# Kernel optimization log

Measured on AMD Instinct MI355X. Metric: run time of the kernel, lower is better.

Reference implementation:

```python
"""Hybrid decoder trunk: DEPTH layers, each a macaron block
  x += 1/2 * SwiGLU_1(RMSNorm(x))
  x += W_out( g_pool * P_pool(PoolMixer) + g_attn * P_attn(SWA-GQA with sinks) )   [parallel gated branches on one RMSNorm(x)]
  x += 1/2 * SwiGLU_2(RMSNorm(x))
Input x: (BATCH, SEQ, D_MODEL) float32. Output: (BATCH, SEQ, D_MODEL).
All token mixing is causal (position t reads positions <= t).
"""
import jax, jax.numpy as jnp
from jax import lax

D_MODEL = 1024
BATCH = 8
SEQ = 8192
DEPTH = 4

POOL_WINDOWS = (2, 4, 8, 16)
POOL_GROUPS = len(POOL_WINDOWS)
POOL_GROUP_DIM = D_MODEL // 8
POOL_DIM = POOL_GROUPS * POOL_GROUP_DIM
POOL_WMAX = max(POOL_WINDOWS)
HEAD_DIM = 64
N_Q_HEADS = D_MODEL // 128
N_KV_HEADS = 2
GQA_GROUP = N_Q_HEADS // N_KV_HEADS
ATTN_DIM = N_Q_HEADS * HEAD_DIM
KV_DIM = N_KV_HEADS * HEAD_DIM
WINDOW = 128
BLOCK = 128
ROPE_THETA = 500000.0
ROT_DIM = HEAD_DIM // 4
N_BRANCHES = 2
IN_DIM = POOL_DIM + ATTN_DIM + 2 * KV_DIM + N_BRANCHES * D_MODEL
D_FF = 2816
EPS = 1e-6


def rmsnorm(x, g):
    xf = x.astype(jnp.float32)
    y = xf * lax.rsqrt(jnp.mean(xf * xf, axis=-1, keepdims=True) + EPS)
    return (y * g.astype(jnp.float32)).astype(x.dtype)


def swiglu(h, w_gu, w_down):
    g, u = jnp.split(h @ w_gu, 2, axis=-1)
    return (jax.nn.silu(g) * u) @ w_down


def pool_mixer(u, w_grp, scale):
    """u: (B,S,POOL_DIM). Group g: trailing mean over POOL_WINDOWS[g] positions
    (average over available positions near the start) minus the token, then a
    per-group linear map and a per-channel scale."""
    B, S, _ = u.shape
    uf = u.astype(jnp.float32)
    c = jnp.cumsum(uf, axis=1)
    c_pad = jnp.pad(c, ((0, 0), (POOL_WMAX, 0), (0, 0)))
    t = jnp.arange(S)
    outs = []
    for g, w in enumerate(POOL_WINDOWS):
        lo, hi = g * POOL_GROUP_DIM, (g + 1) * POOL_GROUP_DIM
        win_sum = c[:, :, lo:hi] - c_pad[:, POOL_WMAX - w:POOL_WMAX - w + S, lo:hi]
        count = jnp.minimum(t + 1, w).astype(jnp.float32)[None, :, None]
        outs.append(win_sum / count - uf[:, :, lo:hi])
    d = jnp.stack(outs, axis=2).astype(u.dtype)
    y = jnp.einsum('bsgc,gcd->bsgd', d, w_grp).reshape(B, S, POOL_DIM)
    return y * scale


def partial_rope(x, cos, sin):
    """x: (B,S,H,HEAD_DIM); cos/sin: (S, ROT_DIM//2). Rotates first ROT_DIM dims."""
    half = ROT_DIM // 2
    x1 = x[..., :half].astype(jnp.float32)
    x2 = x[..., half:ROT_DIM].astype(jnp.float32)
    c = cos[None, :, None, :]
    s = sin[None, :, None, :]
    rot = jnp.concatenate([x1 * c - x2 * s, x2 * c + x1 * s], axis=-1).astype(x.dtype)
    return jnp.concatenate([rot, x[..., ROT_DIM:]], axis=-1)


def swa_sink_attention(q, k, v, sinks):
    """q: (B,S,Hq,hd); k,v: (B,S,Hkv,hd); sinks: (Hq,). Banded causal window
    attention: query block n reads key blocks n-1 and n; per-head sink logit
    joins the softmax denominator. Returns (B,S,ATTN_DIM)."""
    B, S = q.shape[0], q.shape[1]
    nb = S // BLOCK
    qb = q.reshape(B, nb, BLOCK, N_KV_HEADS, GQA_GROUP, HEAD_DIM)

    def with_prev(t):
        tb = t.reshape(B, nb, BLOCK, N_KV_HEADS, HEAD_DIM)
        prev = jnp.pad(tb[:, :-1], ((0, 0), (1, 0), (0, 0), (0, 0), (0, 0)))
        return jnp.concatenate([prev, tb], axis=2)

    kb, vb = with_prev(k), with_prev(v)
    s = jnp.einsum('bnqhgd,bnkhd->bnhgqk', qb, kb).astype(jnp.float32) * (HEAD_DIM ** -0.5)
    qi = jnp.arange(BLOCK)[:, None]
    ki = jnp.arange(2 * BLOCK)[None, :]
    diff = qi + BLOCK - ki
    band = (diff >= 0) & (diff < WINDOW)
    valid = (jnp.arange(nb)[:, None, None] > 0) | (ki[None] >= BLOCK)
    mask = band[None] & valid
    s = jnp.where(mask[None, :, None, None], s, -jnp.inf)
    sink = sinks.astype(jnp.float32).reshape(1, 1, N_KV_HEADS, GQA_GROUP, 1, 1)
    m = jnp.maximum(jnp.max(s, axis=-1, keepdims=True), sink)
    p = jnp.exp(s - m)
    denom = jnp.sum(p, axis=-1, keepdims=True) + jnp.exp(sink - m)
    p = (p / denom).astype(v.dtype)
    o = jnp.einsum('bnhgqk,bnkhd->bnqhgd', p, vb)
    return o.reshape(B, S, ATTN_DIM)


def setup_inputs(seed: int = 0) -> dict:
    key = jax.random.key(seed)
    ks = jax.random.split(key, 17)
    f32 = jnp.float32

    def w(k, shape, fan_in):
        return jax.random.normal(k, shape, f32) * (fan_in ** -0.5)

    def gain(k, shape):
        return 1.0 + 0.05 * jax.random.normal(k, shape, f32)

    L = DEPTH
    return {
        "x": jax.random.normal(ks[0], (BATCH, SEQ, D_MODEL), f32),
        "ln_ffn1": gain(ks[1], (L, D_MODEL)),
        "w_ffn1_gu": w(ks[2], (L, D_MODEL, 2 * D_FF), D_MODEL),
        "w_ffn1_down": w(ks[3], (L, D_FF, D_MODEL), D_FF),
        "ln_mix": gain(ks[4], (L, D_MODEL)),
        "w_in": w(ks[5], (L, D_MODEL, IN_DIM), D_MODEL),
        "pool_w": w(ks[6], (L, POOL_GROUPS, POOL_GROUP_DIM, POOL_GROUP_DIM), POOL_GROUP_DIM),
        "pool_scale": 1.0 + 0.1 * jax.random.normal(ks[7], (L, POOL_DIM), f32),
        "w_pool_branch": w(ks[8], (L, POOL_DIM, D_MODEL), POOL_DIM),
        "q_norm": gain(ks[9], (L, HEAD_DIM)),
        "k_norm": gain(ks[10], (L, HEAD_DIM)),
        "sinks": 0.5 * jax.random.normal(ks[11], (L, N_Q_HEADS), f32),
        "w_attn_branch": w(ks[12], (L, ATTN_DIM, D_MODEL), ATTN_DIM),
        "w_out": w(ks[13], (L, D_MODEL, D_MODEL), D_MODEL),
        "ln_ffn2": gain(ks[14], (L, D_MODEL)),
        "w_ffn2_gu": w(ks[15], (L, D_MODEL, 2 * D_FF), D_MODEL),
        "w_ffn2_down": w(ks[16], (L, D_FF, D_MODEL), D_FF),
    }


def reference(x, ln_ffn1, w_ffn1_gu, w_ffn1_down, ln_mix, w_in, pool_w, pool_scale,
              w_pool_branch, q_norm, k_norm, sinks, w_attn_branch, w_out,
              ln_ffn2, w_ffn2_gu, w_ffn2_down):
    B, S, _ = x.shape
    pos = jnp.arange(S, dtype=jnp.float32)
    inv_freq = ROPE_THETA ** (-jnp.arange(0, ROT_DIM, 2, dtype=jnp.float32) / ROT_DIM)
    ang = pos[:, None] * inv_freq[None, :]
    cos, sin = jnp.cos(ang), jnp.sin(ang)
    splits = [POOL_DIM, POOL_DIM + ATTN_DIM, POOL_DIM + ATTN_DIM + KV_DIM,
              POOL_DIM + ATTN_DIM + 2 * KV_DIM]

    for l in range(DEPTH):
        x = x + 0.5 * swiglu(rmsnorm(x, ln_ffn1[l]), w_ffn1_gu[l], w_ffn1_down[l])

        h = rmsnorm(x, ln_mix[l])
        z = h @ w_in[l]
        u_pool, q, k, v, gate_logits = jnp.split(z, splits, axis=-1)

        a = pool_mixer(u_pool, pool_w[l], pool_scale[l]) @ w_pool_branch[l]

        q = rmsnorm(q.reshape(B, S, N_Q_HEADS, HEAD_DIM), q_norm[l])
        k = rmsnorm(k.reshape(B, S, N_KV_HEADS, HEAD_DIM), k_norm[l])
        v = v.reshape(B, S, N_KV_HEADS, HEAD_DIM)
        q = partial_rope(q, cos, sin)
        k = partial_rope(k, cos, sin)
        b = swa_sink_attention(q, k, v, sinks[l]) @ w_attn_branch[l]

        g_pool, g_attn = jnp.split(jax.nn.sigmoid(gate_logits), N_BRANCHES, axis=-1)
        x = x + (g_pool * a + g_attn * b) @ w_out[l]

        x = x + 0.5 * swiglu(rmsnorm(x, ln_ffn2[l]), w_ffn2_gu[l], w_ffn2_down[l])
    return x
```

## Files before the change

kernel.hip:

```cpp
#include <hip/hip_runtime.h>
#include <hip/hip_cooperative_groups.h>
#include <cstdio>
#include <cstdint>
namespace cg = cooperative_groups;

namespace pg8 {
#define PG8_LAS __attribute__((address_space(3)))
typedef unsigned short bf16_t;
typedef short bf16x8 __attribute__((ext_vector_type(8)));
typedef float f32x4 __attribute__((ext_vector_type(4)));
typedef unsigned u32x4 __attribute__((ext_vector_type(4)));
typedef unsigned u32x2 __attribute__((ext_vector_type(2)));
constexpr int BM = 256, BK = 64, HALF = 128, HTB = HALF * BK * 2, STAGE_BYTES = 8 * HTB, NXCD = 8, WGM = 8;

__host__ __device__ __forceinline__ int lds_byte(int r, int c) { const int st = (r >> 4) * 2 + (c >> 5), rr = r & 15, cc = c & 31, ob = rr * 64 + cc * 2; return st * 1024 + (ob ^ (((ob >> 9) & 1) << 5)); }
__host__ __device__ __forceinline__ void stage_rc(int b, int& R, int& C) { const int st = b / 1024, sb = b % 1024, swz = sb ^ (((sb >> 9) & 1) << 5); R = (st >> 1) * 16 + swz / 64; C = (st & 1) * 32 + (swz % 64) / 2; }
__host__ __device__ __forceinline__ int perm32(int rho) { const int n = rho >> 4, i = rho & 15; return 8 * (i >> 2) + 4 * n + (i & 3); }

struct Unit { int pm, pn; };
struct Gemm { const bf16_t* A; const bf16_t* Bt; int M, N, K; };

struct StaticOrder {
    int nM, nN, nwg, G, c;
    __host__ __device__ void init(int M, int N, int G_, int c_) { nM = M / BM; nN = N / BM; nwg = nM * nN; G = G_; c = c_; }
    __host__ __device__ bool next(int i, Unit& u) const {
        const long L = (long)i * G + c; if (L >= nwg) return false;
        int wgid = (int)L; { const int q = nwg / NXCD, r = nwg % NXCD, xcd = wgid % NXCD, off = wgid / NXCD; wgid = (xcd < r ? xcd * (q + 1) : r * (q + 1) + (xcd - r) * q) + off; }
        const int nig = WGM * nN, gid = wgid / nig, fm = gid * WGM, gsz = (nM - fm) < WGM ? (nM - fm) : WGM;
        u.pm = fm + ((wgid % nig) % gsz); u.pn = (wgid % nig) / gsz; return true;
    }
};

__device__ __forceinline__ unsigned cvt_pk_bf16(float lo, float hi) { unsigned r; asm volatile("v_cvt_pk_bf16_f32 %0, %1, %2" : "=v"(r) : "v"(lo), "v"(hi)); return r; }

template <class Epi, bool ALIGN_EPI>
__device__ __forceinline__ void gemm_phase(PG8_LAS unsigned char* lds, const Gemm g, const StaticOrder& S, const Epi& E) {
    int tid = threadIdx.x; asm volatile("" : "+v"(tid));
    const int wid = __builtin_amdgcn_readfirstlane(tid >> 6), lane = tid & 63, wr = wid >> 2, wc = wid & 3, fr = lane & 15, fq = lane >> 4;
    const int K = g.K, nt = K / BK;
    unsigned voffA[2], voffB[2];
#pragma unroll
    for (int i = 0; i < 2; ++i) { int R, C; stage_rc(tid * 16 + i * 8192, R, C); const int Rb = (R & ~31) + perm32(R & 31);
        voffA[i] = (unsigned)(R * K + C) * 2u; voffB[i] = (unsigned)(Rb * K + C) * 2u; }
    const size_t kstep = (size_t)(BK * 2);
    const size_t hstep = (size_t)HALF * K * 2;
    const size_t tstep = 2 * hstep;
    const unsigned ldsw = (unsigned)wid * 1024u;
    const int aoff = lds_byte(wr * 64 + fr, fq * 8), boff = lds_byte(wc * 32 + fr, fq * 8);
#define PG8_SA(b, h) (((b) * 2 + (h)) * HTB)
#define PG8_SB(b, h) ((4 + (b) * 2 + (h)) * HTB)
#define PG8_STAGE(bufoff, gbase, voff) do { _Pragma("unroll") for (int _i = 0; _i < 2; ++_i) \
        __builtin_amdgcn_global_load_lds((const unsigned*)((const char*)(gbase) + (voff)[_i]), (PG8_LAS unsigned*)(lds + (bufoff) + ldsw + _i * 8192), 16, 0, 0); } while (0)
#define PG8_LDA(dst, b, h) do { _Pragma("unroll") for (int m = 0; m < 4; ++m) _Pragma("unroll") for (int k = 0; k < 2; ++k) dst[m][k] = *(const PG8_LAS bf16x8*)(lds + PG8_SA(b, h) + aoff + m * 2048 + k * 1024); } while (0)
#define PG8_LDB(dst, b, h) do { _Pragma("unroll") for (int n = 0; n < 2; ++n) _Pragma("unroll") for (int k = 0; k < 2; ++k) dst[n][k] = *(const PG8_LAS bf16x8*)(lds + PG8_SB(b, h) + boff + n * 2048 + k * 1024); } while (0)
#define PG8_MMA(ai, bj, At, Bt) do { __builtin_amdgcn_s_setprio(1); _Pragma("unroll") for (int m = 0; m < 4; ++m) _Pragma("unroll") for (int n = 0; n < 2; ++n) _Pragma("unroll") for (int k = 0; k < 2; ++k) \
        acc[ai][bj][m][n] = __builtin_amdgcn_mfma_f32_16x16x32_bf16(Bt[n][k], At[m][k], acc[ai][bj][m][n], 0, 0, 0); __builtin_amdgcn_s_setprio(0); } while (0)
#define PG8_WAIT_V(n) asm volatile("s_waitcnt vmcnt(" #n ")" ::: "memory")
#define PG8_WAIT_L(n) asm volatile("s_waitcnt lgkmcnt(" #n ")" ::: "memory")
#define PG8_BAR __builtin_amdgcn_s_barrier()
#define PG8_SCHED __builtin_amdgcn_sched_barrier(0)
    Unit cur, nxt; int ui = 0;
    if (!S.next(0, cur)) return;
    f32x4 acc[2][2][4][2];
#pragma unroll
    for (int a = 0; a < 2; ++a)
#pragma unroll
        for (int b = 0; b < 2; ++b)
#pragma unroll
            for (int m = 0; m < 4; ++m)
#pragma unroll
                for (int n = 0; n < 2; ++n) acc[a][b][m][n] = (f32x4){0.f, 0.f, 0.f, 0.f};
    bf16x8 At[4][2], B0[2][2], B1[2][2];
    typedef float f32x2 __attribute__((ext_vector_type(2)));
    f32x2 rsp = (f32x2){0.f, 0.f};
    PG8_LAS float* rsbuf = (PG8_LAS float*)(lds + STAGE_BYTES + 1024);
    const char* cA = (const char*)g.A + (size_t)cur.pm * tstep; const char* cB = (const char*)g.Bt + (size_t)cur.pn * tstep;
    PG8_STAGE(PG8_SB(0, 0), cB, voffB); PG8_STAGE(PG8_SB(0, 1), cB + hstep, voffB); PG8_STAGE(PG8_SA(0, 0), cA, voffA); PG8_STAGE(PG8_SA(0, 1), cA + hstep, voffA);
    if (wr == 1) PG8_BAR;
    PG8_WAIT_V(2); PG8_BAR;
    PG8_STAGE(PG8_SB(1, 0), cB + kstep, voffB); PG8_STAGE(PG8_SA(1, 0), cA + kstep, voffA); PG8_STAGE(PG8_SB(1, 1), cB + hstep + kstep, voffB);
    PG8_WAIT_V(6); PG8_BAR;
    for (;;) {
        const bool has_next = S.next(ui + 1, nxt);
        const char* nA = has_next ? (const char*)g.A + (size_t)nxt.pm * tstep : cA; const char* nB = has_next ? (const char*)g.Bt + (size_t)nxt.pn * tstep : cB;
        for (int t = 0; t < nt; t += 2) {
            const bool last = (t == nt - 2);
            const char* a1 = cA + (size_t)(t + 1) * kstep;
            const char* a2 = last ? nA : cA + (size_t)(t + 2) * kstep; const char* b2 = last ? nB : cB + (size_t)(t + 2) * kstep;
            const char* a3 = a2 + kstep; const char* b3 = b2 + kstep;
            if constexpr (Epi::NEEDS_RS) { if (last) rsp = *(const f32x2*)(E.ss + ((size_t)(cur.pm * BM + (tid >> 1)) * 4 + (tid & 1) * 2)); }
            PG8_LDB(B0, 0, 0); PG8_LDB(B1, 0, 1); PG8_SCHED; PG8_LDA(At, 0, 0); PG8_STAGE(PG8_SA(1, 1), a1 + hstep, voffA);
            PG8_WAIT_V(8); PG8_WAIT_L(0); PG8_BAR; PG8_MMA(0, 0, At, B0); PG8_MMA(0, 1, At, B1); PG8_BAR; PG8_SCHED;
            PG8_LDA(At, 0, 1); PG8_STAGE(PG8_SB(0, 0), b2, voffB); PG8_STAGE(PG8_SB(0, 1), b2 + hstep, voffB); PG8_STAGE(PG8_SA(0, 0), a2, voffA);
            PG8_WAIT_V(8); PG8_WAIT_L(0); PG8_BAR; PG8_MMA(1, 0, At, B0); PG8_MMA(1, 1, At, B1); PG8_BAR; PG8_SCHED;
            PG8_LDB(B0, 1, 0); PG8_LDB(B1, 1, 1); PG8_SCHED; PG8_LDA(At, 1, 0); PG8_STAGE(PG8_SA(0, 1), a2 + hstep, voffA);
            PG8_WAIT_V(8); PG8_WAIT_L(0); PG8_BAR; PG8_MMA(0, 0, At, B0); PG8_MMA(0, 1, At, B1); PG8_BAR; PG8_SCHED;
            PG8_LDA(At, 1, 1); PG8_STAGE(PG8_SB(1, 0), b3, voffB); PG8_STAGE(PG8_SB(1, 1), b3 + hstep, voffB); PG8_STAGE(PG8_SA(1, 0), a3, voffA);
            PG8_WAIT_V(8); PG8_WAIT_L(0); PG8_BAR; PG8_MMA(1, 0, At, B0); PG8_MMA(1, 1, At, B1); PG8_BAR; PG8_SCHED;
        }
        if constexpr (ALIGN_EPI) { if (wr == 0) PG8_BAR; }
        if constexpr (Epi::NEEDS_RS) {
            float sq = rsp[0] + rsp[1];
            sq += __shfl_xor(sq, 1);
            if ((tid & 1) == 0) rsbuf[tid >> 1] = __builtin_amdgcn_rsqf(sq * (1.f / 1024.f) + 1e-6f);
            PG8_WAIT_L(0); PG8_BAR; asm volatile("" ::: "memory");
        }
        E(acc, cur, wr, wc, fr, fq, rsbuf);
        if (!has_next) break;
#pragma unroll
        for (int a = 0; a < 2; ++a)
#pragma unroll
            for (int b = 0; b < 2; ++b)
#pragma unroll
                for (int m = 0; m < 4; ++m)
#pragma unroll
                    for (int n = 0; n < 2; ++n) acc[a][b][m][n] = (f32x4){0.f, 0.f, 0.f, 0.f};
        cur = nxt; cA = nA; cB = nB; ++ui;
        if constexpr (ALIGN_EPI) { if (wr == 1) PG8_BAR; }
    }
    PG8_WAIT_V(0);
    if constexpr (!ALIGN_EPI) { if (wr == 0) PG8_BAR; }
    PG8_BAR;
#undef PG8_SA
#undef PG8_SB
#undef PG8_STAGE
#undef PG8_LDA
#undef PG8_LDB
#undef PG8_MMA
#undef PG8_WAIT_V
#undef PG8_WAIT_L
#undef PG8_BAR
#undef PG8_SCHED
}
}

using pg8::bf16_t; using pg8::bf16x8; using pg8::f32x4; using pg8::u32x4; using pg8::u32x2; using pg8::Unit; using pg8::cvt_pk_bf16;
typedef float f32x16 __attribute__((ext_vector_type(16)));
#define LAS __attribute__((address_space(3)))

constexpr int DM = 1024, NB = 8, SEQ = 8192, DEPTH = 4, M = NB * SEQ;
constexpr int FF = 2816, NGU = 2 * FF, NIN = 3328, PD = 512, AD = 512, KVD = 128;
constexpr float EPSN = 1e-6f, LOG2E = 1.4426950408889634f;
constexpr float QSCALE = 0.125f * LOG2E;

constexpr size_t MiB = 1u << 20;
constexpr size_t WS_ROPE = 1 * MiB;
constexpr size_t WS_SS = 2 * MiB;
constexpr size_t WS_W = 8 * MiB;
constexpr size_t LW_GU1 = 0, LW_D1 = 11 * MiB, LW_IN = LW_D1 + 11 * MiB / 2, LW_PB = LW_IN + 13 * MiB / 2, LW_AB = LW_PB + 1 * MiB,
                 LW_OUT = LW_AB + 1 * MiB, LW_GU2 = LW_OUT + 2 * MiB, LW_D2 = LW_GU2 + 11 * MiB, LW_BYTES = LW_D2 + 11 * MiB / 2;
static_assert(LW_BYTES == 87 * MiB / 2, "weights per layer");
constexpr size_t WS_XB = 184 * MiB;
constexpr size_t WS_DP = 312 * MiB;
constexpr size_t WS_OA = 376 * MiB;
constexpr size_t WS_BIG = 440 * MiB;
constexpr size_t WS_U = WS_BIG, WS_Q = WS_U + 64 * MiB, WS_K = WS_Q + 64 * MiB, WS_VT = WS_K + 16 * MiB, WS_G = WS_VT + 16 * MiB, WS_END = WS_G + 256 * MiB;
static_assert(WS_W + 4 * LW_BYTES <= WS_XB && WS_BIG + (size_t)M * FF * 2 <= WS_END && WS_END <= 1024 * MiB, "d_ws map");

__device__ __forceinline__ float bf_lo(unsigned w) { return __uint_as_float(w << 16); }
__device__ __forceinline__ float bf_hi(unsigned w) { return __uint_as_float(w & 0xffff0000u); }
__device__ __forceinline__ u32x4 pack8(const f32x4 a, const f32x4 b) { u32x4 w; w.x = cvt_pk_bf16(a[0], a[1]); w.y = cvt_pk_bf16(a[2], a[3]); w.z = cvt_pk_bf16(b[0], b[1]); w.w = cvt_pk_bf16(b[2], b[3]); return w; }

struct EpiGU {
    static constexpr bool NEEDS_RS = true;
    bf16_t* H; const float* ss;
    __device__ __forceinline__ void operator()(const f32x4 (&acc)[2][2][4][2], const Unit& u, int wr, int wc, int fr, int fq, const PG8_LAS float* rsbuf) const {
        const int row0 = u.pm * 256 + wr * 64 + fr, col0 = u.pn * 128 + wc * 32 + 8 * fq;
#pragma unroll
        for (int ai = 0; ai < 2; ++ai)
#pragma unroll
            for (int m = 0; m < 4; ++m) {
                const int row = row0 + ai * 128 + m * 16;
                const float rs = rsbuf[ai * 128 + wr * 64 + m * 16 + fr];
                const float c1 = -LOG2E * rs, rs2 = rs * rs;
                f32x4 h[2];
#pragma unroll
                for (int n = 0; n < 2; ++n) { const f32x4 ag = acc[ai][0][m][n], au = acc[ai][1][m][n];
                    const f32x4 t = ag * c1; f32x4 e;
#pragma unroll
                    for (int k = 0; k < 4; ++k) e[k] = __builtin_amdgcn_exp2f(t[k]);
                    const f32x4 d = e + 1.0f; f32x4 r;
#pragma unroll
                    for (int k = 0; k < 4; ++k) r[k] = __builtin_amdgcn_rcpf(d[k]);
                    h[n] = ((ag * au) * rs2) * r; }
                *(u32x4*)(H + (size_t)row * FF + col0) = pack8(h[0], h[1]);
            }
    }
};

struct EpiResid {
    static constexpr bool NEEDS_RS = false;
    const float* base; float* out; bf16_t* xb; float* ss_out; float scale;
    __device__ __forceinline__ void operator()(const f32x4 (&acc)[2][2][4][2], const Unit& u, int wr, int wc, int fr, int fq, const PG8_LAS float* rsbuf) const {
        const int row0 = u.pm * 256 + wr * 64 + fr, col0 = u.pn * 256 + wc * 32 + 8 * fq;
        PG8_LAS float* sqbuf = (PG8_LAS float*)(rsbuf + 256);
#pragma unroll
        for (int ai = 0; ai < 2; ++ai)
#pragma unroll
            for (int m = 0; m < 4; ++m) {
                const int row = row0 + ai * 128 + m * 16; float sq = 0.f;
#pragma unroll
                for (int bj = 0; bj < 2; ++bj) { const size_t off = (size_t)row * DM + col0 + bj * 128;
                    const f32x4 v0 = *(const f32x4*)(base + off) + acc[ai][bj][m][0] * scale, v1 = *(const f32x4*)(base + off + 4) + acc[ai][bj][m][1] * scale;
                    *(f32x4*)(out + off) = v0; *(f32x4*)(out + off + 4) = v1;
                    if (xb) *(u32x4*)(xb + off) = pack8(v0, v1);
                    sq += (v0[0] * v0[0] + v0[1] * v0[1]) + (v0[2] * v0[2] + v0[3] * v0[3]) + (v1[0] * v1[0] + v1[1] * v1[1]) + (v1[2] * v1[2] + v1[3] * v1[3]); }
                if (ss_out) { sq += __shfl_xor(sq, 16); sq += __shfl_xor(sq, 32);
                    if (fq == 0) sqbuf[(ai * 128 + wr * 64 + m * 16 + fr) * 4 + wc] = sq; }
                if (m == 3) asm volatile("" ::: "memory");
            }
        if (ss_out) {
            asm volatile("s_waitcnt lgkmcnt(0)" ::: "memory"); __builtin_amdgcn_s_barrier(); asm volatile("" ::: "memory");
            const int t = (wr * 4 + wc) * 64 + fq * 16 + fr;
            if (t < 256) { const f32x4 p = *(const PG8_LAS f32x4*)(sqbuf + t * 4); ss_out[(size_t)(u.pm * 256 + t) * 4 + u.pn] = (p[0] + p[1]) + (p[2] + p[3]); }
        }
    }
};

struct EpiWin {
    static constexpr bool NEEDS_RS = true;
    const float* ss; bf16_t *U, *Q, *Kb, *VT, *G; const float *qn, *kn, *rope;
    __device__ __forceinline__ void operator()(const f32x4 (&acc)[2][2][4][2], const Unit& u, int wr, int wc, int fr, int fq, const PG8_LAS float* rsbuf) const {
        const int row0 = u.pm * 256 + wr * 64 + fr, pn = u.pn;
        if (pn < 2 || pn >= 5) {
            const bool sig = pn >= 5;
            bf16_t* dst = sig ? G + (pn - 5) * 256 : U + pn * 256; const int ld = sig ? 2048 : 512;
            dst += wc * 32 + 8 * fq;
#pragma unroll
            for (int ai = 0; ai < 2; ++ai)
#pragma unroll
                for (int m = 0; m < 4; ++m) {
                    const int row = row0 + ai * 128 + m * 16;
                    const float rs = rsbuf[ai * 128 + wr * 64 + m * 16 + fr];
#pragma unroll
                    for (int bj = 0; bj < 2; ++bj) { f32x4 v0 = acc[ai][bj][m][0] * rs, v1 = acc[ai][bj][m][1] * rs;
                        if (sig) {
#pragma unroll
                            for (int e = 0; e < 4; ++e) { v0[e] = __builtin_amdgcn_rcpf(1.f + __builtin_amdgcn_exp2f(-LOG2E * v0[e])); v1[e] = __builtin_amdgcn_rcpf(1.f + __builtin_amdgcn_exp2f(-LOG2E * v1[e])); } }
                        *(u32x4*)(dst + (size_t)row * ld + bj * 128) = pack8(v0, v1); }
                }
        } else if (pn < 4 || wc < 2) {
            const bool isq = pn < 4;
            const float* gain = isq ? qn : kn;
            const f32x4 g00 = *(const f32x4*)(gain + (fq < 2 ? 4 * fq : 8 * fq)), g01 = *(const f32x4*)(gain + (fq < 2 ? 4 * fq + 8 : 8 * fq + 4));
            const f32x4 g10 = *(const f32x4*)(gain + 32 + 8 * fq), g11 = *(const f32x4*)(gain + 36 + 8 * fq);
            const float osc = isq ? QSCALE : 1.f;
            bf16_t* dst = isq ? Q + (4 * (pn - 2) + wc) * 64 : Kb + wc * 64; const int ld = isq ? AD : KVD;
            dst += 8 * fq;
#pragma unroll
            for (int ai = 0; ai < 2; ++ai)
#pragma unroll
                for (int m = 0; m < 4; ++m) {
                    const int row = row0 + ai * 128 + m * 16;
                    const float rs = rsbuf[ai * 128 + wr * 64 + m * 16 + fr];
                    f32x4 a = acc[ai][0][m][0] * rs, b = acc[ai][0][m][1] * rs, c = acc[ai][1][m][0] * rs, d = acc[ai][1][m][1] * rs;
                    float sq = (a[0] * a[0] + a[1] * a[1]) + (a[2] * a[2] + a[3] * a[3]) + (b[0] * b[0] + b[1] * b[1]) + (b[2] * b[2] + b[3] * b[3])
                             + (c[0] * c[0] + c[1] * c[1]) + (c[2] * c[2] + c[3] * c[3]) + (d[0] * d[0] + d[1] * d[1]) + (d[2] * d[2] + d[3] * d[3]);
                    sq += __shfl_xor(sq, 16); sq += __shfl_xor(sq, 32);
                    const float rq = __builtin_amdgcn_rsqf(sq * (1.f / 64.f) + EPSN);
                    a = a * rq * g00; b = b * rq * g01; c = c * (rq * osc) * g10; d = d * (rq * osc) * g11;
                    const int t = row & (SEQ - 1);
                    const f32x4 cs = *(const f32x4*)(rope + t * 16 + 4 * (fq & 1)), sn = *(const f32x4*)(rope + t * 16 + 8 + 4 * (fq & 1));
                    const f32x4 ra = a * cs - b * sn, rb = b * cs + a * sn;
                    if (fq < 2) { a = ra; b = rb; }
                    a = a * osc; b = b * osc;
                    *(u32x4*)(dst + (size_t)row * ld) = pack8(a, b);
                    *(u32x4*)(dst + (size_t)row * ld + 32) = pack8(c, d);
                    if (m & 1) asm volatile("" ::: "memory");
                }
        } else {
            const int hv = wc - 2;
#pragma unroll
            for (int ai = 0; ai < 2; ++ai)
#pragma unroll
                for (int m = 0; m < 4; ++m) {
                    const int row = row0 + ai * 128 + m * 16;
                    const float rs = rsbuf[ai * 128 + wr * 64 + m * 16 + fr];
                    bf16_t* vb = VT + ((size_t)((row >> 13) * 2 + hv) * 64 + 8 * fq) * SEQ + (row & (SEQ - 1));
#pragma unroll
                    for (int bj = 0; bj < 2; ++bj)
#pragma unroll
                        for (int n = 0; n < 2; ++n) { const f32x4 v = acc[ai][bj][m][n] * rs;
                            const unsigned w0 = cvt_pk_bf16(v[0], v[1]), w1 = cvt_pk_bf16(v[2], v[3]);
                            bf16_t* p = vb + (size_t)(32 * bj + 4 * n) * SEQ;
                            p[0] = (bf16_t)(w0 & 0xffffu); p[SEQ] = (bf16_t)(w0 >> 16); p[2 * SEQ] = (bf16_t)(w1 & 0xffffu); p[3 * SEQ] = (bf16_t)(w1 >> 16); }
                }
        }
    }
};

template <bool SECOND> struct EpiBranch {
    static constexpr bool NEEDS_RS = false;
    bf16_t* Mb; const bf16_t* G;
    __device__ __forceinline__ void operator()(const f32x4 (&acc)[2][2][4][2], const Unit& u, int wr, int wc, int fr, int fq, const PG8_LAS float* rsbuf) const {
        const int row0 = u.pm * 256 + wr * 64 + fr, col0 = u.pn * 256 + wc * 32 + 8 * fq;
#pragma unroll
        for (int ai = 0; ai < 2; ++ai)
#pragma unroll
            for (int m = 0; m < 4; ++m) {
                const int row = row0 + ai * 128 + m * 16;
#pragma unroll
                for (int bj = 0; bj < 2; ++bj) { const int col = col0 + bj * 128;
                    const u32x4 gw = *(const u32x4*)(G + (size_t)row * 2048 + (SECOND ? 1024 : 0) + col);
                    f32x4 v0 = acc[ai][bj][m][0] * (f32x4){bf_lo(gw.x), bf_hi(gw.x), bf_lo(gw.y), bf_hi(gw.y)};
                    f32x4 v1 = acc[ai][bj][m][1] * (f32x4){bf_lo(gw.z), bf_hi(gw.z), bf_lo(gw.w), bf_hi(gw.w)};
                    bf16_t* mp = Mb + (size_t)row * DM + col;
                    if (SECOND) { const u32x4 pw = *(const u32x4*)mp;
                        v0 = v0 + (f32x4){bf_lo(pw.x), bf_hi(pw.x), bf_lo(pw.y), bf_hi(pw.y)}; v1 = v1 + (f32x4){bf_lo(pw.z), bf_hi(pw.z), bf_lo(pw.w), bf_hi(pw.w)}; }
                    *(u32x4*)mp = pack8(v0, v1); }
            }
    }
};

__device__ __forceinline__ int sigma_inv4(int d4) { return d4 < 16 ? 8 * ((d4 >> 2) & 1) + 4 * (d4 >> 3) : d4; }
template <int MODE> __device__ __forceinline__ int src_group(int n0, bool& perm) {
    perm = false;
    if (MODE == 0) return n0;
    if (MODE == 1) { const int tile = n0 >> 8, loc = n0 & 255; return loc < 128 ? tile * 128 + loc : FF + tile * 128 + (loc - 128); }
    if (n0 < 512 || n0 >= 1280) return n0;
    const int pn = n0 >> 8, loc = n0 & 255, bj = loc >> 7, wc = (loc & 127) >> 5;
    if (pn < 4) { perm = (bj == 0); return 512 + (4 * (pn - 2) + wc) * 64 + 32 * bj; }
    if (wc < 2) { perm = (bj == 0); return 1024 + 64 * wc + 32 * bj; }
    return 1152 + 64 * (wc - 2) + 32 * bj;
}
struct TItem { const float* W; const float* gain; bf16_t* WT; int K, N, mode, r; };
__device__ __forceinline__ int src_group_rt(int mode, int n0, bool& perm) { if (mode == 1) return src_group<1>(n0, perm); if (mode == 2) return src_group<2>(n0, perm); return src_group<0>(n0, perm); }
__device__ __forceinline__ void titem_load(const TItem& t, int lane, f32x4 (&v)[8], int& jd) {
    const int nblk = t.N / 32, kb = t.r / nblk, nb = t.r % nblk, k0 = 64 * kb, n0 = 32 * nb;
    bool perm; const int src = src_group_rt(t.mode, n0, perm);
    const int c4 = 4 * (lane & 7); jd = perm ? sigma_inv4(c4) : c4;
#pragma unroll
    for (int i = 0; i < 8; ++i) { const int kk = 8 * i + (lane >> 3);
        v[i] = *(const f32x4*)(t.W + (size_t)(k0 + kk) * t.N + src + c4);
        if (t.gain) v[i] = v[i] * t.gain[k0 + kk]; }
}
__device__ __forceinline__ void titem_store(const TItem& t, LAS float* scr, int lane, const f32x4 (&v)[8], int jd) {
    const int nblk = t.N / 32, kb = t.r / nblk, nb = t.r % nblk, k0 = 64 * kb, n0 = 32 * nb;
#pragma unroll
    for (int i = 0; i < 8; ++i) { const int kk = 8 * i + (lane >> 3); LAS float* s = scr + kk * 33 + jd; s[0] = v[i][0]; s[1] = v[i][1]; s[2] = v[i][2]; s[3] = v[i][3]; }
    asm volatile("s_waitcnt lgkmcnt(0)" ::: "memory");
    const int c = lane & 7;
#pragma unroll
    for (int j = 0; j < 4; ++j) { const int n = (lane >> 3) + 8 * j; const LAS float* s = scr + (8 * c) * 33 + n;
        u32x4 o; o.x = cvt_pk_bf16(s[0 * 33], s[1 * 33]); o.y = cvt_pk_bf16(s[2 * 33], s[3 * 33]); o.z = cvt_pk_bf16(s[4 * 33], s[5 * 33]); o.w = cvt_pk_bf16(s[6 * 33], s[7 * 33]);
        *(u32x4*)(t.WT + (size_t)(n0 + n) * t.K + k0 + 8 * c) = o; }
    asm volatile("s_waitcnt lgkmcnt(0)" ::: "memory");
}

struct Args {
    const float *x, *ln1, *wgu1, *wd1, *lnm, *win, *poolw, *pscale, *wpb, *qn, *kn, *sinks, *wab, *wout, *ln2, *wgu2, *wd2;
    float* out; unsigned char* ws;
};

__device__ __forceinline__ float wave_sum(float v) {
#pragma unroll
    for (int o = 1; o < 64; o <<= 1) v += __shfl_xor(v, o);
    return v;
}

__device__ __forceinline__ void prologue(const Args& a, LAS unsigned char* lds, int gw, int NGW, int lane, int wave) {
    LAS float* scr = (LAS float*)(lds + wave * 16384);
    unsigned char* ws = a.ws;
// ... 109 lines not shown
    const bf16_t* vp = VT + ((size_t)(b * 2 + hk) * 64 + i) * SEQ + 8 * hi;
#pragma unroll
    for (int j = 0; j < 5; ++j) { const int jj = j < jmin ? jmin : j; const int kb = q0 - 128 + 32 * jj;
#pragma unroll
        for (int ks = 0; ks < 2; ++ks)
#pragma unroll
            for (int dt = 0; dt < 2; ++dt) vf[j][ks][dt] = *(const bf16x8*)(vp + (size_t)(32 * dt) * SEQ + kb + 16 * ks); }
    const float NEG = -INFINITY;
    float mx = sink2;
#pragma unroll
    for (int j = 0; j < 5; ++j) {
#pragma unroll
        for (int r = 0; r < 16; ++r) { const int kk = 8 * hi + (r & 7) + 16 * (r >> 3);
            bool ok = j >= jmin;
            if (j == 0) ok = ok && (kk >= i + 1);
            if (j == 4) ok = ok && (kk <= i);
            sc[j][r] = ok ? sc[j][r] : NEG;
            mx = fmaxf(mx, sc[j][r]); } }
    mx = fmaxf(mx, __shfl_xor(mx, 32));
    float l = 0.f;
    f32x16 o[2]; o[0] = (f32x16){}; o[1] = (f32x16){};
#pragma unroll
    for (int j = 0; j < 5; ++j) {
#pragma unroll
        for (int r = 0; r < 16; ++r) { sc[j][r] = __builtin_amdgcn_exp2f(sc[j][r] - mx); l += sc[j][r]; }
        u32x4 pw[2];
        pw[0] = (u32x4){cvt_pk_bf16(sc[j][0], sc[j][1]), cvt_pk_bf16(sc[j][2], sc[j][3]), cvt_pk_bf16(sc[j][4], sc[j][5]), cvt_pk_bf16(sc[j][6], sc[j][7])};
        pw[1] = (u32x4){cvt_pk_bf16(sc[j][8], sc[j][9]), cvt_pk_bf16(sc[j][10], sc[j][11]), cvt_pk_bf16(sc[j][12], sc[j][13]), cvt_pk_bf16(sc[j][14], sc[j][15])};
#pragma unroll
        for (int ks = 0; ks < 2; ++ks)
#pragma unroll
            for (int dt = 0; dt < 2; ++dt) o[dt] = __builtin_amdgcn_mfma_f32_32x32x16_bf16(vf[j][ks][dt], __builtin_bit_cast(bf16x8, pw[ks]), o[dt], 0, 0, 0);
        __builtin_amdgcn_sched_barrier(0);
    }
    l += __shfl_xor(l, 32);
    l += __builtin_amdgcn_exp2f(sink2 - mx);
    const float rl = 1.0f / l;
    bf16_t* op = Oa + (rowbase + q0 + i) * AD + h * 64 + 4 * hi;
#pragma unroll
    for (int dt = 0; dt < 2; ++dt)
#pragma unroll
        for (int rq = 0; rq < 4; ++rq) { u32x2 w; w.x = cvt_pk_bf16(o[dt][4 * rq] * rl, o[dt][4 * rq + 1] * rl); w.y = cvt_pk_bf16(o[dt][4 * rq + 2] * rl, o[dt][4 * rq + 3] * rl);
            *(u32x2*)(op + 32 * dt + 8 * rq) = w; }
}

__device__ __forceinline__ void mixer_phase(const Args& a, int l, int gw, int NGW, int lane) {
    asm volatile("" : "+v"(lane));
    unsigned char* ws = a.ws;
    const bf16_t* U = (const bf16_t*)(ws + WS_U); bf16_t* Dp = (bf16_t*)(ws + WS_DP);
    for (int it = gw; it < (M / 32) * 4; it += NGW) {
        const int g = it & 3, chunk = it >> 2;
        const int row0 = chunk * 32 + (lane >> 4) * 8, ch = g * 128 + (lane & 15) * 8;
        if (g == 0) pool_item<2>(U, Dp, row0, ch); else if (g == 1) pool_item<4>(U, Dp, row0, ch); else if (g == 2) pool_item<8>(U, Dp, row0, ch); else pool_item<16>(U, Dp, row0, ch);
    }
    const bf16_t* Q = (const bf16_t*)(ws + WS_Q); const bf16_t* Kb = (const bf16_t*)(ws + WS_K); const bf16_t* VT = (const bf16_t*)(ws + WS_VT); bf16_t* Oa = (bf16_t*)(ws + WS_OA);
    for (int it = gw; it < NB * 8 * (SEQ / 32); it += NGW) {
        const int g = it & 3, qb = (it >> 2) & 255, hk = (it >> 10) & 1, b = it >> 11, h = hk * 4 + g;
        const float sink2 = a.sinks[l * 8 + h] * LOG2E;
        attn_item(Q, Kb, VT, Oa, sink2, b, h, qb * 32, lane);
    }
}


#define XB_TMO      128
#define XB_XCNT(j)  (256  + 64 * (j))
#define XB_XSUB(j)  (1280 + 64 * (j))
#define XB_XGEN(j)  (2304 + 64 * (j))
#define XB_TOP      3328
#define XB_TOPGEN   3392
#define XCD_BAR_WORDS 3456
#define XB_SPIN_CAP (1u << 22)
__device__ __forceinline__ unsigned xb_ld(unsigned* p)              { return __hip_atomic_load(p, __ATOMIC_RELAXED, __HIP_MEMORY_SCOPE_AGENT); }
__device__ __forceinline__ unsigned xb_add(unsigned* p, unsigned v) { return __hip_atomic_fetch_add(p, v, __ATOMIC_RELAXED, __HIP_MEMORY_SCOPE_AGENT); }
__device__ __forceinline__ unsigned xb_xcc_id() { return (unsigned)__builtin_amdgcn_s_getreg((3 << 11) | 20) & 0xFu; }
#define XB_SPIN(cond, bar) do { unsigned _sp = 0; while (cond) { __builtin_amdgcn_s_sleep(1); \
    if ((++_sp & 255u) == 0u) { if (xb_ld(&(bar)[XB_TMO])) break; if (_sp > XB_SPIN_CAP) { atomicAdd(&(bar)[XB_TMO], 1u); break; } } } } while (0)
__device__ __forceinline__ void xcd_barrier_post(unsigned* bar) { if (threadIdx.x == 0) (void)xb_add(&bar[XB_XCNT(xb_xcc_id())], 1u); }
__device__ __forceinline__ void xcd_barrier_complete(unsigned* bar, unsigned x, unsigned& nloc, unsigned& nx) {
    const unsigned G = gridDim.x * gridDim.y * gridDim.z;
    unsigned sum, cnt, mine, sp = 0u;
    for (;;) {
        sum = 0u; cnt = 0u; mine = 0u;
#pragma unroll
        for (unsigned j = 0; j < 16; ++j) { const unsigned c = xb_ld(&bar[XB_XCNT(j)]); sum += c; cnt += (c > 0u) ? 1u : 0u; mine = (j == x) ? c : mine; }
        if (sum == G) break;
        __builtin_amdgcn_s_sleep(1);
        if ((++sp & 255u) == 0u) { if (xb_ld(&bar[XB_TMO])) break; if (sp > XB_SPIN_CAP) { atomicAdd(&bar[XB_TMO], 1u); break; } }
    }
    nloc = mine > 0u ? mine : 1u; nx = cnt > 0u ? cnt : 1u;
}
__device__ __forceinline__ void xcd_barrier(unsigned* bar_in, volatile LAS unsigned* st) {
    asm volatile("s_waitcnt vmcnt(0)" ::: "memory");
    __syncthreads();
    int t0 = threadIdx.x; asm volatile("" : "+v"(t0));
    if (t0 == 0) {
        unsigned* bar = bar_in; asm volatile("" : "+s"(bar));
        const unsigned bx = xb_xcc_id();
        __builtin_amdgcn_s_waitcnt(0);
        unsigned nloc = st[0], nx = st[1];
        if (nloc == 0u) { xcd_barrier_complete(bar, bx, nloc, nx); st[0] = nloc; st[1] = nx; }
        const unsigned old = xb_add(&bar[XB_XSUB(bx)], 1u);
        const unsigned gen = old / nloc;
        if (old + 1u == (gen + 1u) * nloc) {
            __builtin_amdgcn_fence(__ATOMIC_RELEASE, "agent");
            asm volatile("s_waitcnt vmcnt(0)" ::: "memory");
            const unsigned og = xb_add(&bar[XB_TOP], 1u);
            const unsigned tg = og / nx;
            if (og + 1u == (tg + 1u) * nx) xb_add(&bar[XB_TOPGEN], 1u);
            else XB_SPIN(xb_ld(&bar[XB_TOPGEN]) == tg, bar);
            __builtin_amdgcn_fence(__ATOMIC_ACQUIRE, "agent");
            xb_add(&bar[XB_XGEN(bx)], 1u);
            asm volatile("s_waitcnt vmcnt(0)" ::: "memory");
        } else {
            XB_SPIN(xb_ld(&bar[XB_XGEN(bx)]) == gen, bar);
            __builtin_amdgcn_fence(__ATOMIC_ACQUIRE, "agent");
            asm volatile("s_waitcnt vmcnt(0)" ::: "memory");
        }
    }
    __syncthreads();
}

constexpr int LDS_BYTES = 131072 + 8192;
__global__ void __launch_bounds__(512, 2) fwd_kernel(Args a) {
    extern __shared__ __attribute__((aligned(16))) unsigned char lds_raw[];
    LAS unsigned char* lds = (LAS unsigned char*)lds_raw;
    cg::grid_group grid = cg::this_grid();
    grid.sync();
    if (threadIdx.x < 16) ((volatile LAS unsigned*)(lds + 131072))[threadIdx.x] = 0u;
    __syncthreads();
    xcd_barrier_post((unsigned*)a.ws);
#define GRID_SYNC() xcd_barrier((unsigned*)a.ws, (volatile LAS unsigned*)(lds + 131072 + 32))
    const int tid = threadIdx.x, lane = tid & 63, wave = __builtin_amdgcn_readfirstlane(tid >> 6);
    const int G = gridDim.x, gw = blockIdx.x * 8 + wave, NGW = G * 8;
    unsigned char* ws = a.ws;
    float* ss = (float*)(ws + WS_SS);
    bf16_t* XB = (bf16_t*)(ws + WS_XB); bf16_t* H = (bf16_t*)(ws + WS_BIG);
    bf16_t* Mb = (bf16_t*)(ws + WS_U);

    prologue(a, lds, gw, NGW, lane, wave);
    GRID_SYNC();

#pragma unroll 1
    for (int l = 0; l < DEPTH; ++l) {
        const unsigned char* wl = ws + WS_W + (size_t)l * LW_BYTES;
        pg8::StaticOrder S;
        {
            pg8::Gemm g{XB, (const bf16_t*)(wl + LW_GU1), M, NGU, DM}; S.init(M, NGU, G, (int)blockIdx.x);
            EpiGU E{H, ss};
            pg8::gemm_phase<EpiGU, true>(lds, g, S, E);
        }
        GRID_SYNC();
        {
            pg8::Gemm g{H, (const bf16_t*)(wl + LW_D1), M, DM, FF}; S.init(M, DM, G, (int)blockIdx.x);
            EpiResid E{l == 0 ? a.x : a.out, a.out, XB, ss, 0.5f};
            pg8::gemm_phase<EpiResid, true>(lds, g, S, E);
        }
        GRID_SYNC();
        {
            pg8::Gemm g{XB, (const bf16_t*)(wl + LW_IN), M, NIN, DM}; S.init(M, NIN, G, (int)blockIdx.x);
            EpiWin E{ss, (bf16_t*)(ws + WS_U), (bf16_t*)(ws + WS_Q), (bf16_t*)(ws + WS_K), (bf16_t*)(ws + WS_VT), (bf16_t*)(ws + WS_G),
                     a.qn + l * 64, a.kn + l * 64, (const float*)(ws + WS_ROPE)};
            pg8::gemm_phase<EpiWin, true>(lds, g, S, E);
        }
        GRID_SYNC();
        mixer_phase(a, l, gw, NGW, lane);
        GRID_SYNC();
        {
            S.init(M, DM, G, (int)blockIdx.x);
            pg8::Gemm g1{(const bf16_t*)(ws + WS_DP), (const bf16_t*)(wl + LW_PB), M, DM, PD};
            EpiBranch<false> E1{Mb, (const bf16_t*)(ws + WS_G)};
            pg8::gemm_phase<EpiBranch<false>, true>(lds, g1, S, E1);
            pg8::Gemm g2{(const bf16_t*)(ws + WS_OA), (const bf16_t*)(wl + LW_AB), M, DM, AD};
            EpiBranch<true> E2{Mb, (const bf16_t*)(ws + WS_G)};
            pg8::gemm_phase<EpiBranch<true>, true>(lds, g2, S, E2);
        }
        GRID_SYNC();
        {
            pg8::Gemm g{Mb, (const bf16_t*)(wl + LW_OUT), M, DM, DM}; S.init(M, DM, G, (int)blockIdx.x);
            EpiResid E{a.out, a.out, XB, ss, 1.0f};
            pg8::gemm_phase<EpiResid, true>(lds, g, S, E);
        }
        GRID_SYNC();
        {
            pg8::Gemm g{XB, (const bf16_t*)(wl + LW_GU2), M, NGU, DM}; S.init(M, NGU, G, (int)blockIdx.x);
            EpiGU E{H, ss};
            pg8::gemm_phase<EpiGU, true>(lds, g, S, E);
        }
        GRID_SYNC();
        {
            pg8::Gemm g{H, (const bf16_t*)(wl + LW_D2), M, DM, FF}; S.init(M, DM, G, (int)blockIdx.x);
            EpiResid E{a.out, a.out, l < DEPTH - 1 ? XB : nullptr, l < DEPTH - 1 ? ss : nullptr, 0.5f};
            pg8::gemm_phase<EpiResid, true>(lds, g, S, E);
        }
        if (l < DEPTH - 1) GRID_SYNC();
    }
}

extern "C" void kernel_launch(void* const* d_in, const int* in_sizes, int n_in, void* d_out, int out_size, void* d_ws, size_t ws_size, hipStream_t stream) {
    static int grid = 0;
    if (grid == 0) {
        if (n_in != 17 || in_sizes[0] != M * DM || out_size != M * DM || ws_size < WS_END) { fprintf(stderr, "kernel_launch: unexpected shapes (n_in %d, in0 %d, out %d, ws %zu)\n", n_in, n_in > 0 ? in_sizes[0] : -1, out_size, ws_size); grid = -1; return; }
        int dev = 0, cus = 0, per_cu = 0;
        if (hipGetDevice(&dev) != hipSuccess || hipDeviceGetAttribute(&cus, hipDeviceAttributeMultiprocessorCount, dev) != hipSuccess) { grid = -1; return; }
        if (hipFuncSetAttribute((const void*)fwd_kernel, hipFuncAttributeMaxDynamicSharedMemorySize, LDS_BYTES) != hipSuccess) { fprintf(stderr, "kernel_launch: hipFuncSetAttribute failed\n"); grid = -1; return; }
        if (hipOccupancyMaxActiveBlocksPerMultiprocessor(&per_cu, (const void*)fwd_kernel, 512, LDS_BYTES) != hipSuccess || per_cu < 1) per_cu = 1;
        (void)hipGetLastError();
        grid = cus * per_cu;
    }
    if (grid < 0) return;
    Args a{};
    a.x = (const float*)d_in[0]; a.ln1 = (const float*)d_in[1]; a.wgu1 = (const float*)d_in[2]; a.wd1 = (const float*)d_in[3]; a.lnm = (const float*)d_in[4];
    a.win = (const float*)d_in[5]; a.poolw = (const float*)d_in[6]; a.pscale = (const float*)d_in[7]; a.wpb = (const float*)d_in[8]; a.qn = (const float*)d_in[9];
    a.kn = (const float*)d_in[10]; a.sinks = (const float*)d_in[11]; a.wab = (const float*)d_in[12]; a.wout = (const float*)d_in[13]; a.ln2 = (const float*)d_in[14];
    a.wgu2 = (const float*)d_in[15]; a.wd2 = (const float*)d_in[16];
    a.out = (float*)d_out; a.ws = (unsigned char*)d_ws;
    void* args[] = {&a};
    if (hipMemsetAsync(d_ws, 0, 16384, stream) != hipSuccess) { fprintf(stderr, "kernel_launch: hipMemsetAsync failed\n"); return; }
    const hipError_t e = hipLaunchCooperativeKernel((const void*)fwd_kernel, dim3(grid), dim3(512), args, LDS_BYTES, stream);
    if (e != hipSuccess) fprintf(stderr, "kernel_launch: cooperative launch failed: %s (grid %d)\n", hipGetErrorString(e), grid);
}
```

Measured before the change: 12.91 ms.

## Keep residual stream in bf16 and block-tile the FFN hidden activation layout

```diff
diff --git a/kernel.hip b/kernel.hip
--- a/kernel.hip
+++ b/kernel.hip
@@ -33,7 +33,7 @@
 
 __device__ __forceinline__ unsigned cvt_pk_bf16(float lo, float hi) { unsigned r; asm volatile("v_cvt_pk_bf16_f32 %0, %1, %2" : "=v"(r) : "v"(lo), "v"(hi)); return r; }
 
-template <class Epi, bool ALIGN_EPI>
+template <class Epi, bool ALIGN_EPI, bool ABLK = false>
 __device__ __forceinline__ void gemm_phase(PG8_LAS unsigned char* lds, const Gemm g, const StaticOrder& S, const Epi& E) {
     int tid = threadIdx.x; asm volatile("" : "+v"(tid));
     const int wid = __builtin_amdgcn_readfirstlane(tid >> 6), lane = tid & 63, wr = wid >> 2, wc = wid & 3, fr = lane & 15, fq = lane >> 4;
@@ -41,10 +41,11 @@
     unsigned voffA[2], voffB[2];
 #pragma unroll
     for (int i = 0; i < 2; ++i) { int R, C; stage_rc(tid * 16 + i * 8192, R, C); const int Rb = (R & ~31) + perm32(R & 31);
-        voffA[i] = (unsigned)(R * K + C) * 2u; voffB[i] = (unsigned)(Rb * K + C) * 2u; }
+        voffA[i] = (unsigned)(R * (ABLK ? BK : K) + C) * 2u; voffB[i] = (unsigned)(Rb * K + C) * 2u; }
     const size_t kstep = (size_t)(BK * 2);
     const size_t hstep = (size_t)HALF * K * 2;
     const size_t tstep = 2 * hstep;
+    const size_t kstepA = ABLK ? (size_t)(BM * BK * 2) : kstep, hstepA = ABLK ? (size_t)(HALF * BK * 2) : hstep;
     const unsigned ldsw = (unsigned)wid * 1024u;
     const int aoff = lds_byte(wr * 64 + fr, fq * 8), boff = lds_byte(wc * 32 + fr, fq * 8);
 #define PG8_SA(b, h) (((b) * 2 + (h)) * HTB)
@@ -75,25 +76,25 @@
     f32x2 rsp = (f32x2){0.f, 0.f};
     PG8_LAS float* rsbuf = (PG8_LAS float*)(lds + STAGE_BYTES + 1024);
     const char* cA = (const char*)g.A + (size_t)cur.pm * tstep; const char* cB = (const char*)g.Bt + (size_t)cur.pn * tstep;
-    PG8_STAGE(PG8_SB(0, 0), cB, voffB); PG8_STAGE(PG8_SB(0, 1), cB + hstep, voffB); PG8_STAGE(PG8_SA(0, 0), cA, voffA); PG8_STAGE(PG8_SA(0, 1), cA + hstep, voffA);
+    PG8_STAGE(PG8_SB(0, 0), cB, voffB); PG8_STAGE(PG8_SB(0, 1), cB + hstep, voffB); PG8_STAGE(PG8_SA(0, 0), cA, voffA); PG8_STAGE(PG8_SA(0, 1), cA + hstepA, voffA);
     if (wr == 1) PG8_BAR;
     PG8_WAIT_V(2); PG8_BAR;
-    PG8_STAGE(PG8_SB(1, 0), cB + kstep, voffB); PG8_STAGE(PG8_SA(1, 0), cA + kstep, voffA); PG8_STAGE(PG8_SB(1, 1), cB + hstep + kstep, voffB);
+    PG8_STAGE(PG8_SB(1, 0), cB + kstep, voffB); PG8_STAGE(PG8_SA(1, 0), cA + kstepA, voffA); PG8_STAGE(PG8_SB(1, 1), cB + hstep + kstep, voffB);
     PG8_WAIT_V(6); PG8_BAR;
     for (;;) {
         const bool has_next = S.next(ui + 1, nxt);
         const char* nA = has_next ? (const char*)g.A + (size_t)nxt.pm * tstep : cA; const char* nB = has_next ? (const char*)g.Bt + (size_t)nxt.pn * tstep : cB;
         for (int t = 0; t < nt; t += 2) {
             const bool last = (t == nt - 2);
-            const char* a1 = cA + (size_t)(t + 1) * kstep;
-            const char* a2 = last ? nA : cA + (size_t)(t + 2) * kstep; const char* b2 = last ? nB : cB + (size_t)(t + 2) * kstep;
-            const char* a3 = a2 + kstep; const char* b3 = b2 + kstep;
+            const char* a1 = cA + (size_t)(t + 1) * kstepA;
+            const char* a2 = last ? nA : cA + (size_t)(t + 2) * kstepA; const char* b2 = last ? nB : cB + (size_t)(t + 2) * kstep;
+            const char* a3 = a2 + kstepA; const char* b3 = b2 + kstep;
             if constexpr (Epi::NEEDS_RS) { if (last) rsp = *(const f32x2*)(E.ss + ((size_t)(cur.pm * BM + (tid >> 1)) * 4 + (tid & 1) * 2)); }
-            PG8_LDB(B0, 0, 0); PG8_LDB(B1, 0, 1); PG8_SCHED; PG8_LDA(At, 0, 0); PG8_STAGE(PG8_SA(1, 1), a1 + hstep, voffA);
+            PG8_LDB(B0, 0, 0); PG8_LDB(B1, 0, 1); PG8_SCHED; PG8_LDA(At, 0, 0); PG8_STAGE(PG8_SA(1, 1), a1 + hstepA, voffA);
             PG8_WAIT_V(8); PG8_WAIT_L(0); PG8_BAR; PG8_MMA(0, 0, At, B0); PG8_MMA(0, 1, At, B1); PG8_BAR; PG8_SCHED;
             PG8_LDA(At, 0, 1); PG8_STAGE(PG8_SB(0, 0), b2, voffB); PG8_STAGE(PG8_SB(0, 1), b2 + hstep, voffB); PG8_STAGE(PG8_SA(0, 0), a2, voffA);
             PG8_WAIT_V(8); PG8_WAIT_L(0); PG8_BAR; PG8_MMA(1, 0, At, B0); PG8_MMA(1, 1, At, B1); PG8_BAR; PG8_SCHED;
-            PG8_LDB(B0, 1, 0); PG8_LDB(B1, 1, 1); PG8_SCHED; PG8_LDA(At, 1, 0); PG8_STAGE(PG8_SA(0, 1), a2 + hstep, voffA);
+            PG8_LDB(B0, 1, 0); PG8_LDB(B1, 1, 1); PG8_SCHED; PG8_LDA(At, 1, 0); PG8_STAGE(PG8_SA(0, 1), a2 + hstepA, voffA);
             PG8_WAIT_V(8); PG8_WAIT_L(0); PG8_BAR; PG8_MMA(0, 0, At, B0); PG8_MMA(0, 1, At, B1); PG8_BAR; PG8_SCHED;
             PG8_LDA(At, 1, 1); PG8_STAGE(PG8_SB(1, 0), b3, voffB); PG8_STAGE(PG8_SB(1, 1), b3 + hstep, voffB); PG8_STAGE(PG8_SA(1, 0), a3, voffA);
             PG8_WAIT_V(8); PG8_WAIT_L(0); PG8_BAR; PG8_MMA(1, 0, At, B0); PG8_MMA(1, 1, At, B1); PG8_BAR; PG8_SCHED;
@@ -165,12 +166,11 @@
     static constexpr bool NEEDS_RS = true;
     bf16_t* H; const float* ss;
     __device__ __forceinline__ void operator()(const f32x4 (&acc)[2][2][4][2], const Unit& u, int wr, int wc, int fr, int fq, const PG8_LAS float* rsbuf) const {
-        const int row0 = u.pm * 256 + wr * 64 + fr, col0 = u.pn * 128 + wc * 32 + 8 * fq;
+        bf16_t* hb = H + ((size_t)(u.pm * (FF / 64) + 2 * u.pn + (wc >> 1)) * 256 + wr * 64 + fr) * 64 + (wc & 1) * 32 + 8 * fq;
 #pragma unroll
         for (int ai = 0; ai < 2; ++ai)
 #pragma unroll
             for (int m = 0; m < 4; ++m) {
-                const int row = row0 + ai * 128 + m * 16;
                 const float rs = rsbuf[ai * 128 + wr * 64 + m * 16 + fr];
                 const float c1 = -LOG2E * rs, rs2 = rs * rs;
                 f32x4 h[2];
@@ -183,14 +183,14 @@
 #pragma unroll
                     for (int k = 0; k < 4; ++k) r[k] = __builtin_amdgcn_rcpf(d[k]);
                     h[n] = ((ag * au) * rs2) * r; }
-                *(u32x4*)(H + (size_t)row * FF + col0) = pack8(h[0], h[1]);
+                *(u32x4*)(hb + (ai * 128 + m * 16) * 64) = pack8(h[0], h[1]);
             }
     }
 };
 
 struct EpiResid {
     static constexpr bool NEEDS_RS = false;
-    const float* base; float* out; bf16_t* xb; float* ss_out; float scale;
+    bf16_t* xb; float* outf; float* ss_out; float scale;
     __device__ __forceinline__ void operator()(const f32x4 (&acc)[2][2][4][2], const Unit& u, int wr, int wc, int fr, int fq, const PG8_LAS float* rsbuf) const {
         const int row0 = u.pm * 256 + wr * 64 + fr, col0 = u.pn * 256 + wc * 32 + 8 * fq;
         PG8_LAS float* sqbuf = (PG8_LAS float*)(rsbuf + 256);
@@ -201,13 +201,15 @@
                 const int row = row0 + ai * 128 + m * 16; float sq = 0.f;
 #pragma unroll
                 for (int bj = 0; bj < 2; ++bj) { const size_t off = (size_t)row * DM + col0 + bj * 128;
-                    const f32x4 v0 = *(const f32x4*)(base + off) + acc[ai][bj][m][0] * scale, v1 = *(const f32x4*)(base + off + 4) + acc[ai][bj][m][1] * scale;
-                    *(f32x4*)(out + off) = v0; *(f32x4*)(out + off + 4) = v1;
-                    if (xb) *(u32x4*)(xb + off) = pack8(v0, v1);
-                    sq += (v0[0] * v0[0] + v0[1] * v0[1]) + (v0[2] * v0[2] + v0[3] * v0[3]) + (v1[0] * v1[0] + v1[1] * v1[1]) + (v1[2] * v1[2] + v1[3] * v1[3]); }
+                    const u32x4 xw = *(const u32x4*)(xb + off);
+                    const f32x4 v0 = (f32x4){bf_lo(xw.x), bf_hi(xw.x), bf_lo(xw.y), bf_hi(xw.y)} + acc[ai][bj][m][0] * scale;
+                    const f32x4 v1 = (f32x4){bf_lo(xw.z), bf_hi(xw.z), bf_lo(xw.w), bf_hi(xw.w)} + acc[ai][bj][m][1] * scale;
+                    if (outf) { *(f32x4*)(outf + off) = v0; *(f32x4*)(outf + off + 4) = v1; }
+                    else { const u32x4 w = pack8(v0, v1); *(u32x4*)(xb + off) = w;
+                        const f32x4 r0 = (f32x4){bf_lo(w.x), bf_hi(w.x), bf_lo(w.y), bf_hi(w.y)}, r1 = (f32x4){bf_lo(w.z), bf_hi(w.z), bf_lo(w.w), bf_hi(w.w)};
+                        sq += (r0[0] * r0[0] + r0[1] * r0[1]) + (r0[2] * r0[2] + r0[3] * r0[3]) + (r1[0] * r1[0] + r1[1] * r1[1]) + (r1[2] * r1[2] + r1[3] * r1[3]); } }
                 if (ss_out) { sq += __shfl_xor(sq, 16); sq += __shfl_xor(sq, 32);
                     if (fq == 0) sqbuf[(ai * 128 + wr * 64 + m * 16 + fr) * 4 + wc] = sq; }
-                if (m == 3) asm volatile("" ::: "memory");
             }
         if (ss_out) {
             asm volatile("s_waitcnt lgkmcnt(0)" ::: "memory"); __builtin_amdgcn_s_barrier(); asm volatile("" ::: "memory");
@@ -623,8 +625,8 @@
         GRID_SYNC();
         {
             pg8::Gemm g{H, (const bf16_t*)(wl + LW_D1), M, DM, FF}; S.init(M, DM, G, (int)blockIdx.x);
-            EpiResid E{l == 0 ? a.x : a.out, a.out, XB, ss, 0.5f};
-            pg8::gemm_phase<EpiResid, true>(lds, g, S, E);
+            EpiResid E{XB, nullptr, ss, 0.5f};
+            pg8::gemm_phase<EpiResid, true, true>(lds, g, S, E);
         }
         GRID_SYNC();
         {
@@ -648,7 +650,7 @@
         GRID_SYNC();
         {
             pg8::Gemm g{Mb, (const bf16_t*)(wl + LW_OUT), M, DM, DM}; S.init(M, DM, G, (int)blockIdx.x);
-            EpiResid E{a.out, a.out, XB, ss, 1.0f};
+            EpiResid E{XB, nullptr, ss, 1.0f};
             pg8::gemm_phase<EpiResid, true>(lds, g, S, E);
         }
         GRID_SYNC();
@@ -660,8 +662,8 @@
         GRID_SYNC();
         {
             pg8::Gemm g{H, (const bf16_t*)(wl + LW_D2), M, DM, FF}; S.init(M, DM, G, (int)blockIdx.x);
-            EpiResid E{a.out, a.out, l < DEPTH - 1 ? XB : nullptr, l < DEPTH - 1 ? ss : nullptr, 0.5f};
-            pg8::gemm_phase<EpiResid, true>(lds, g, S, E);
+            EpiResid E{XB, l < DEPTH - 1 ? nullptr : a.out, l < DEPTH - 1 ? ss : nullptr, 0.5f};
+            pg8::gemm_phase<EpiResid, true, true>(lds, g, S, E);
         }
         if (l < DEPTH - 1) GRID_SYNC();
     }
```

Result: faster. 12.10 ms (-6.3%).
